# Performance work log

Measured on AMD Instinct MI355X. Metric: run time of the kernel, lower is better.

Reference implementation:

```python
"""Bidirectional hybrid encoder trunk: DEPTH parallel-head-group layers.

Each layer: sandwich RMSNorm around ONE mixer sub-layer in which a single combined
input projection feeds three parallel head groups (2-D neighbourhood attention,
chunked gMLP spatial gating, Conformer convolution module). Each group is
multiplied by its own SiLU gate path, the groups are concatenated and passed
through ONE output projection.

Inputs:  x (BATCH, SEQ, D_MODEL) float32 plus per-layer parameters stacked on a
         leading DEPTH axis.
Output:  (BATCH, SEQ, D_MODEL)
"""
import jax, jax.numpy as jnp
from jax import lax
import numpy as np

D_MODEL = 2048
BATCH = 4
SEQ = 2048
DEPTH = 2

GRID_W = 64
WIN_H_MAX = 8
WIN_W = 16
A_HEAD_DIM = 128
D_A = D_MODEL // 2
A_HEADS = D_A // A_HEAD_DIM
CHUNK = 128
D_B = D_MODEL // 4
B_GROUPS = 4
B_GROUP_DIM = D_B // B_GROUPS
D_C = D_MODEL // 4
CONV_W = 31
D_MIX = D_A + D_B + D_C
SPLIT_SIZES = [D_A] * 4 + [D_B] * 3 + [D_C] * 3
D_IN = sum(SPLIT_SIZES)
EPS = 1e-6


def rms_norm(x, g):
    xf = x.astype(jnp.float32)
    y = xf * lax.rsqrt(jnp.mean(xf * xf, axis=-1, keepdims=True) + EPS)
    return (y * g.astype(jnp.float32)).astype(x.dtype)


def layer_norm(x, g, b):
    xf = x.astype(jnp.float32)
    mu = jnp.mean(xf, axis=-1, keepdims=True)
    xc = xf - mu
    var = jnp.mean(xc * xc, axis=-1, keepdims=True)
    y = xc * lax.rsqrt(var + EPS) * g.astype(jnp.float32) + b.astype(jnp.float32)
    return y.astype(x.dtype)


def neighbourhood_attention(q, k, v, rpb):
    """q,k,v: (B, T, D_A); rpb: (A_HEADS, 2*WIN_H_MAX-1, 2*WIN_W-1). Returns (B, T, D_A)."""
    bsz, t, _ = q.shape
    rows = t // GRID_W
    kh = min(WIN_H_MAX, rows)

    def to_grid(z):
        return z.reshape(bsz, rows, GRID_W, A_HEADS, A_HEAD_DIM).transpose(0, 3, 1, 2, 4)

    qg = to_grid(q) * (A_HEAD_DIM ** -0.5)
    kg = to_grid(k)
    vg = to_grid(v)
    cols = np.arange(GRID_W)
    col_start = np.clip(cols - WIN_W // 2, 0, GRID_W - WIN_W)
    col_idx = col_start[:, None] + np.arange(WIN_W)[None, :]
    dc = col_idx - cols[:, None] + (WIN_W - 1)
    rpb_f = rpb.astype(jnp.float32)

    def one_row(r):
        rs = jnp.clip(r - kh // 2, 0, rows - kh)
        k_rows = lax.dynamic_slice_in_dim(kg, rs, kh, axis=2)
        v_rows = lax.dynamic_slice_in_dim(vg, rs, kh, axis=2)
        k_win = k_rows[:, :, :, col_idx, :]
        v_win = v_rows[:, :, :, col_idx, :]
        q_row = lax.dynamic_index_in_dim(qg, r, axis=2, keepdims=False)
        s = jnp.einsum('bhwd,bhiwjd->bhwij', q_row, k_win).astype(jnp.float32)
        dr = rs + jnp.arange(kh) - r + (WIN_H_MAX - 1)
        bias = rpb_f[:, dr][:, :, dc].transpose(0, 2, 1, 3)
        s = s + bias[None]
        p = jax.nn.softmax(s.reshape(bsz, A_HEADS, GRID_W, kh * WIN_W), axis=-1)
        p = p.reshape(bsz, A_HEADS, GRID_W, kh, WIN_W).astype(v.dtype)
        return jnp.einsum('bhwij,bhiwjd->bhwd', p, v_win)

    out = lax.map(one_row, jnp.arange(rows))
    return out.transpose(1, 0, 3, 2, 4).reshape(bsz, t, D_A)


def spatial_gating(u, v, ln_g, ln_b, w_s, b_s):
    """gMLP spatial gating unit over chunks of CHUNK positions. u,v: (B,T,D_B)."""
    bsz, t, _ = u.shape
    u = jax.nn.gelu(u, approximate=False)
    v = layer_norm(jax.nn.gelu(v, approximate=False), ln_g, ln_b)
    vc = v.reshape(bsz, t // CHUNK, CHUNK, B_GROUPS, B_GROUP_DIM)
    s = jnp.einsum('gts,bnsgc->bntgc', w_s, vc) + b_s.T[None, None, :, :, None]
    return u * s.reshape(bsz, t, D_B)


def conformer_conv(a, b, conv_w, conv_b, ln_g, ln_b, pw_w, pw_b):
    """GLU -> centred depthwise conv (width CONV_W) -> channel norm -> swish -> pointwise."""
    h = a * jax.nn.sigmoid(b)
    h = lax.conv_general_dilated(
        h, conv_w, window_strides=(1,), padding=[(CONV_W // 2, CONV_W // 2)],
        dimension_numbers=('NWC', 'WIO', 'NWC'), feature_group_count=D_C) + conv_b
    h = jax.nn.silu(layer_norm(h, ln_g, ln_b))
    return h @ pw_w + pw_b


def setup_inputs(seed: int = 0) -> dict:
    key = jax.random.key(seed)
    ks = jax.random.split(key, 16)
    f32 = jnp.float32
    nrm = lambda k, shape, s: jax.random.normal(k, shape, f32) * s
    return {
        'x': nrm(ks[0], (BATCH, SEQ, D_MODEL), 1.0),
        'pre_norm_g': 1.0 + nrm(ks[1], (DEPTH, D_MODEL), 0.02),
        'w_in': nrm(ks[2], (DEPTH, D_MODEL, D_IN), D_MODEL ** -0.5),
        'attn_rpb': nrm(ks[3], (DEPTH, A_HEADS, 2 * WIN_H_MAX - 1, 2 * WIN_W - 1), 0.1),
        'sgu_ln_g': 1.0 + nrm(ks[4], (DEPTH, D_B), 0.02),
        'sgu_ln_b': nrm(ks[5], (DEPTH, D_B), 0.01),
        'sgu_w': nrm(ks[6], (DEPTH, B_GROUPS, CHUNK, CHUNK), CHUNK ** -0.5),
        'sgu_b': 1.0 + nrm(ks[7], (DEPTH, B_GROUPS, CHUNK), 0.01),
        'conv_w': nrm(ks[8], (DEPTH, CONV_W, 1, D_C), CONV_W ** -0.5),
        'conv_b': nrm(ks[9], (DEPTH, D_C), 0.01),
        'conv_ln_g': 1.0 + nrm(ks[10], (DEPTH, D_C), 0.02),
        'conv_ln_b': nrm(ks[11], (DEPTH, D_C), 0.01),
        'conv_pw_w': nrm(ks[12], (DEPTH, D_C, D_C), D_C ** -0.5),
        'conv_pw_b': nrm(ks[13], (DEPTH, D_C), 0.01),
        'w_out': nrm(ks[14], (DEPTH, D_MIX, D_MODEL), D_MIX ** -0.5),
        'post_norm_g': 1.0 + nrm(ks[15], (DEPTH, D_MODEL), 0.02),
    }


def reference(x, pre_norm_g, w_in, attn_rpb, sgu_ln_g, sgu_ln_b, sgu_w, sgu_b,
              conv_w, conv_b, conv_ln_g, conv_ln_b, conv_pw_w, conv_pw_b,
              w_out, post_norm_g):
    offsets = np.cumsum(SPLIT_SIZES)[:-1].tolist()
    for l in range(DEPTH):
        h = rms_norm(x, pre_norm_g[l])
        z = h @ w_in[l]
        q, k, v, g_a, u_b, v_b, g_b, a_c, b_c, g_c = jnp.split(z, offsets, axis=-1)
        y_a = neighbourhood_attention(q, k, v, attn_rpb[l]) * jax.nn.silu(g_a)
        y_b = spatial_gating(u_b, v_b, sgu_ln_g[l], sgu_ln_b[l], sgu_w[l], sgu_b[l]) * jax.nn.silu(g_b)
        y_c = conformer_conv(a_c, b_c, conv_w[l], conv_b[l], conv_ln_g[l], conv_ln_b[l],
                             conv_pw_w[l], conv_pw_b[l]) * jax.nn.silu(g_c)
        y = jnp.concatenate([y_a, y_b, y_c], axis=-1) @ w_out[l]
        x = x + rms_norm(y, post_norm_g[l])
    return x
```

## Files before the change

### kernel.hip

```cpp
#include <hip/hip_runtime.h>
#include <hip/hip_cooperative_groups.h>
#include <cstdio>
namespace cg = cooperative_groups;

#define LAS __attribute__((address_space(3)))
typedef unsigned short bf16_t;
typedef short bf16x8 __attribute__((ext_vector_type(8)));
typedef float f32x4 __attribute__((ext_vector_type(4)));
typedef float f32x2 __attribute__((ext_vector_type(2)));
typedef unsigned u32x4 __attribute__((ext_vector_type(4)));
typedef unsigned u32x2 __attribute__((ext_vector_type(2)));

constexpr int DM = 2048, NB = 4, SEQ = 2048, MTOK = NB * SEQ, DEPTH = 2;
constexpr int DIN = 7168, DMIX = 2048;
constexpr int OFF_Q = 0, OFF_K = 1024, OFF_V = 2048, OFF_GA = 3072, OFF_UB = 4096, OFF_VB = 4608, OFF_GB = 5120, OFF_AC = 5632, OFF_BC = 6144, OFF_GC = 6656;
constexpr float EPS = 1e-6f;

constexpr size_t MiB = 1u << 20;
constexpr size_t WS_WIN = 0;
constexpr size_t WS_WOUT = 56 * MiB;
constexpr size_t WS_PW = 72 * MiB;
constexpr size_t WS_SGW = 73 * MiB;
constexpr size_t WS_SSQ = 74 * MiB;
constexpr size_t WS_CTL = 75 * MiB;
constexpr size_t CTL_BYTES = 16384;
constexpr size_t WS_H = 76 * MiB;
constexpr size_t WS_Z = 108 * MiB;
constexpr size_t WS_VT = 220 * MiB;
constexpr size_t WS_YC = 236 * MiB;
constexpr size_t WS_Y = 268 * MiB;
constexpr size_t WS_X1 = 332 * MiB;
constexpr size_t WS_END = 396 * MiB;

constexpr int LDS_BYTES = 147456;

__device__ __forceinline__ unsigned cvt_pk_bf16(float lo, float hi) { unsigned r; asm volatile("v_cvt_pk_bf16_f32 %0, %1, %2" : "=v"(r) : "v"(lo), "v"(hi)); return r; }
__device__ __forceinline__ float bf_lo(unsigned w) { return __uint_as_float(w << 16); }
__device__ __forceinline__ float bf_hi(unsigned w) { return __uint_as_float(w & 0xffff0000u); }
__device__ __forceinline__ float wave_sum(float v) {
#pragma unroll
    for (int o = 1; o < 64; o <<= 1) v += __shfl_xor(v, o);
    return v;
}
__device__ __forceinline__ float gelu_f(float v) { return 0.5f * v * (1.0f + erff(v * 0.70710678118f)); }
__device__ __forceinline__ float sigmoid_f(float v) { return 1.0f / (1.0f + __expf(-v)); }
__device__ __forceinline__ float silu_f(float v) { return v / (1.0f + __expf(-v)); }
#define LDS_WAIT() asm volatile("s_waitcnt lgkmcnt(0)" ::: "memory")

namespace pg8 {
constexpr int BM = 256, BK = 64, HALF = 128, HTB = HALF * BK * 2, STAGE_BYTES = 8 * HTB, NXCD = 8, WGM = 8;
__device__ __forceinline__ int lds_byte(int r, int c) { const int st = (r >> 4) * 2 + (c >> 5), rr = r & 15, cc = c & 31, ob = rr * 64 + cc * 2; return st * 1024 + (ob ^ (((ob >> 9) & 1) << 5)); }
__device__ __forceinline__ void stage_rc(int b, int& R, int& C) { const int st = b / 1024, sb = b % 1024, swz = sb ^ (((sb >> 9) & 1) << 5); R = (st >> 1) * 16 + swz / 64; C = (st & 1) * 32 + (swz % 64) / 2; }
__device__ __forceinline__ int perm32(int rho) { const int n = rho >> 4, i = rho & 15; return 8 * (i >> 2) + 4 * n + (i & 3); }

struct Unit { int pm, pn; };
struct Gemm { const bf16_t* A; const bf16_t* Bt; int M, N, K; };

struct StaticOrder {
    int nM, nN, nwg, G, c, skip_from, skip;
    __device__ void init(int M, int N, int G_, int c_, int skip_from_, int skip_) { nM = M / BM; nN = N / BM; nwg = nM * nN; G = G_; c = c_; skip_from = skip_from_; skip = skip_; }
    __device__ bool next(int i, Unit& u) const {
        const long L = (long)i * G + c; if (L >= nwg) return false;
        int wgid = (int)L; { const int q = nwg / NXCD, r = nwg % NXCD, xcd = wgid % NXCD, off = wgid / NXCD; wgid = (xcd < r ? xcd * (q + 1) : r * (q + 1) + (xcd - r) * q) + off; }
        const int nig = WGM * nN, gid = wgid / nig, fm = gid * WGM, gsz = (nM - fm) < WGM ? (nM - fm) : WGM;
        u.pm = fm + ((wgid % nig) % gsz); u.pn = (wgid % nig) / gsz;
        if (u.pn >= skip_from) u.pn += skip;
        return true;
    }
    __device__ __forceinline__ void a_ready(const Unit&) const {}
    __device__ __forceinline__ void done(const Unit&) const {}
};

struct EpiBf16 {
    static constexpr bool PERM = true;
    bf16_t* O; int ldc;
    __device__ __forceinline__ void operator()(const f32x4 (&acc)[2][2][4][2], const Unit& u, int wr, int wc, int fr, int fq) const {
        const int row0 = u.pm * BM + wr * 64 + fr; const int col0 = u.pn * BM + wc * 32 + 8 * fq;
#pragma unroll
        for (int ai = 0; ai < 2; ++ai)
// ... 134 lines not shown
        *(u32x4*)(WT + (size_t)(n0 + n) * K + k0 + 8 * c) = o; }
    LDS_WAIT(); asm volatile("" ::: "memory");
}

template <bool HAS_Y, bool WRITE_X, bool WRITE_H>
__device__ __forceinline__ void row_update(const float* xrow, const float* yrow, const float* ssq_row, const float* gpost, const float* gpre, float* xout, bf16_t* hout, int lane) {
    f32x4 v[8];
    const f32x4* xr = (const f32x4*)xrow + lane;
#pragma unroll
    for (int j = 0; j < 8; ++j) v[j] = xr[64 * j];
    if (HAS_Y) {
        float s = ssq_row[lane & 31];
#pragma unroll
        for (int o = 1; o < 32; o <<= 1) s += __shfl_xor(s, o);
        const float rstd = 1.0f / sqrtf(s * (1.0f / DM) + EPS);
        const f32x4* yr = (const f32x4*)yrow + lane; const f32x4* gp = (const f32x4*)gpost + lane;
#pragma unroll
        for (int j = 0; j < 8; ++j) { const f32x4 y = yr[64 * j], g = gp[64 * j]; v[j] = v[j] + (y * rstd) * g; }
    }
    if (WRITE_X) { f32x4* xo = (f32x4*)xout + lane;
#pragma unroll
        for (int j = 0; j < 8; ++j) xo[64 * j] = v[j]; }
    if (WRITE_H) {
        float s2 = 0.f;
#pragma unroll
        for (int j = 0; j < 8; ++j) s2 += (v[j][0] * v[j][0] + v[j][1] * v[j][1]) + (v[j][2] * v[j][2] + v[j][3] * v[j][3]);
        const float rstd2 = 1.0f / sqrtf(wave_sum(s2) * (1.0f / DM) + EPS);
        const f32x4* gq = (const f32x4*)gpre + lane; u32x2* ho = (u32x2*)hout + lane;
#pragma unroll
        for (int j = 0; j < 8; ++j) { const f32x4 g = gq[64 * j]; u32x2 w; w.x = cvt_pk_bf16(v[j][0] * rstd2 * g[0], v[j][1] * rstd2 * g[1]); w.y = cvt_pk_bf16(v[j][2] * rstd2 * g[2], v[j][3] * rstd2 * g[3]); ho[64 * j] = w; }
    }
}

__device__ __forceinline__ void attn_wave_item(const bf16_t* Z, const bf16_t* VT, const float* rpb, bf16_t* YC, int b, int h, int r, int j, int lane) {
    const int fr = lane & 15, fq = lane >> 4;
    const int rs = min(max(r - 4, 0), 24);
    const int kc0 = (j == 0) ? 0 : (j == 1) ? 8 : (j == 2) ? 24 : 32;
    const int w = j * 16 + fr;
    const int tokq = b * SEQ + r * 64 + w;
    const int cs = min(max(w - 8, 0), 48);
    bf16x8 qf[4];
    { const bf16_t* qp = Z + (size_t)tokq * DIN + OFF_Q + h * 128 + 32 * fq;
#pragma unroll
      for (int s = 0; s < 4; ++s) qf[s] = *(const bf16x8*)(qp + 8 * s); }
    f32x4 sacc[8][2];
    const int kcl = 8 * (fr >> 2) + (fr & 3);
#pragma unroll
    for (int i = 0; i < 8; ++i)
#pragma unroll
        for (int hf = 0; hf < 2; ++hf) {
            const int tok = b * SEQ + (rs + i) * 64 + kc0 + kcl + 4 * hf;
            const bf16_t* kp = Z + (size_t)tok * DIN + OFF_K + h * 128 + 32 * fq;
            f32x4 a = (f32x4){0.f, 0.f, 0.f, 0.f};
#pragma unroll
            for (int s = 0; s < 4; ++s) a = __builtin_amdgcn_mfma_f32_16x16x32_bf16(*(const bf16x8*)(kp + 8 * s), qf[s], a, 0, 0, 0);
            sacc[i][hf] = a;
        }
    const float scale = 0.08838834764831845f;
    const float* rp = rpb + h * (15 * 31);
    float mx = -1e30f;
#pragma unroll
    for (int i = 0; i < 8; ++i) {
        const int dr = rs + i - r + 7;
#pragma unroll
        for (int hf = 0; hf < 2; ++hf)
#pragma unroll
            for (int rg = 0; rg < 4; ++rg) {
                const int kc = kc0 + 8 * fq + 4 * hf + rg;
                const bool valid = (kc >= cs) && (kc < cs + 16);
                const int dc = min(max(kc - w + 15, 0), 30);
                const float sv = sacc[i][hf][rg] * scale + rp[dr * 31 + dc];
                sacc[i][hf][rg] = valid ? sv : -1e30f;
                mx = fmaxf(mx, sacc[i][hf][rg]);
            }
    }
    mx = fmaxf(mx, __shfl_xor(mx, 16)); mx = fmaxf(mx, __shfl_xor(mx, 32));
    float sum = 0.f;
    bf16x8 pf[8];
#pragma unroll
    for (int i = 0; i < 8; ++i) {
        float pv[8];
#pragma unroll
        for (int hf = 0; hf < 2; ++hf)
#pragma unroll
            for (int rg = 0; rg < 4; ++rg) { const float sv = sacc[i][hf][rg]; const float pe = (sv > -1e29f) ? __expf(sv - mx) : 0.f; pv[hf * 4 + rg] = pe; sum += pe; }
        u32x4 pk; pk.x = cvt_pk_bf16(pv[0], pv[1]); pk.y = cvt_pk_bf16(pv[2], pv[3]); pk.z = cvt_pk_bf16(pv[4], pv[5]); pk.w = cvt_pk_bf16(pv[6], pv[7]);
        pf[i] = __builtin_bit_cast(bf16x8, pk);
    }
    sum += __shfl_xor(sum, 16); sum += __shfl_xor(sum, 32);
    const float inv = 1.0f / sum;
    f32x4 oacc[8];
#pragma unroll
    for (int dt = 0; dt < 8; ++dt) oacc[dt] = (f32x4){0.f, 0.f, 0.f, 0.f};
#pragma unroll
    for (int i = 0; i < 8; ++i) {
        const bf16_t* vp = VT + (size_t)(h * 128 + fr) * MTOK + b * SEQ + (rs + i) * 64 + kc0 + 8 * fq;
#pragma unroll
        for (int dt = 0; dt < 8; ++dt) oacc[dt] = __builtin_amdgcn_mfma_f32_16x16x32_bf16(*(const bf16x8*)(vp + (size_t)(16 * dt) * MTOK), pf[i], oacc[dt], 0, 0, 0);
    }
    const bf16_t* gp = Z + (size_t)tokq * DIN + OFF_GA + h * 128 + 4 * fq;
    bf16_t* op = YC + (size_t)tokq * DMIX + h * 128 + 4 * fq;
#pragma unroll
    for (int dt = 0; dt < 8; ++dt) {
        const u32x2 gw = *(const u32x2*)(gp + 16 * dt);
        const float g0 = silu_f(bf_lo(gw.x)), g1 = silu_f(bf_hi(gw.x)), g2 = silu_f(bf_lo(gw.y)), g3 = silu_f(bf_hi(gw.y));
        u32x2 o; o.x = cvt_pk_bf16(oacc[dt][0] * inv * g0, oacc[dt][1] * inv * g1); o.y = cvt_pk_bf16(oacc[dt][2] * inv * g2, oacc[dt][3] * inv * g3);
        *(u32x2*)(op + 16 * dt) = o;
    }
}

constexpr int SGU_ROWB = 272;
__device__ __forceinline__ void sgu_item(LAS unsigned char* lds, const bf16_t* Z, const bf16_t* SGW, const float* ln_g, const float* ln_b, const float* b_s, bf16_t* YC, int item, int wid, int lane) {
    const int g = item & 3, bn = item >> 2;
    const int tk0 = bn * 128;
    const int fr = lane & 15, fq = lane >> 4;
    float lg[8], lb[8];
    { const f32x4* gp4 = (const f32x4*)(ln_g + 8 * lane); const f32x4* bp4 = (const f32x4*)(ln_b + 8 * lane); const f32x4 a0 = gp4[0], a1 = gp4[1], c0 = bp4[0], c1 = bp4[1];
      lg[0] = a0[0]; lg[1] = a0[1]; lg[2] = a0[2]; lg[3] = a0[3]; lg[4] = a1[0]; lg[5] = a1[1]; lg[6] = a1[2]; lg[7] = a1[3];
      lb[0] = c0[0]; lb[1] = c0[1]; lb[2] = c0[2]; lb[3] = c0[3]; lb[4] = c1[0]; lb[5] = c1[1]; lb[6] = c1[2]; lb[7] = c1[3]; }
    for (int it = 0; it < 16; ++it) {
        const int s = 16 * wid + it;
        const u32x4 raw = *(const u32x4*)(Z + (size_t)(tk0 + s) * DIN + OFF_VB + 8 * lane);
        float x[8]; x[0] = bf_lo(raw.x); x[1] = bf_hi(raw.x); x[2] = bf_lo(raw.y); x[3] = bf_hi(raw.y); x[4] = bf_lo(raw.z); x[5] = bf_hi(raw.z); x[6] = bf_lo(raw.w); x[7] = bf_hi(raw.w);
        float sm = 0.f;
#pragma unroll
        for (int e = 0; e < 8; ++e) { x[e] = gelu_f(x[e]); sm += x[e]; }
        const float mean = wave_sum(sm) * (1.0f / 512.0f);
        float sq = 0.f;
#pragma unroll
        for (int e = 0; e < 8; ++e) { x[e] -= mean; sq += x[e] * x[e]; }
        const float rstd = 1.0f / sqrtf(wave_sum(sq) * (1.0f / 512.0f) + EPS);
        if ((lane >> 4) == g) {
            const int cl = 8 * (lane & 15);
#pragma unroll
            for (int e = 0; e < 8; ++e) { const float y = x[e] * rstd * lg[e] + lb[e]; *(LAS bf16_t*)(lds + (cl + e) * SGU_ROWB + s * 2) = (bf16_t)(cvt_pk_bf16(y, 0.f) & 0xffffu); }
        }
    }
    __syncthreads();
    bf16x8 wf[4];
    { const bf16_t* wp = SGW + (size_t)(g * 128 + 16 * wid + fr) * 128 + 8 * fq;
#pragma unroll
      for (int ks = 0; ks < 4; ++ks) wf[ks] = *(const bf16x8*)(wp + 32 * ks); }
    f32x4 acc[8];
#pragma unroll
    for (int ct = 0; ct < 8; ++ct) {
        f32x4 a = (f32x4){0.f, 0.f, 0.f, 0.f};
#pragma unroll
        for (int ks = 0; ks < 4; ++ks) { const bf16x8 vf = *(const LAS bf16x8*)(lds + (16 * ct + fr) * SGU_ROWB + (32 * ks + 8 * fq) * 2); a = __builtin_amdgcn_mfma_f32_16x16x32_bf16(vf, wf[ks], a, 0, 0, 0); }
        acc[ct] = a;
    }
    const int t = 16 * wid + fr, tok = tk0 + t;
    const float bs = b_s[g * 128 + t];
    const bf16_t* zr = Z + (size_t)tok * DIN + g * 128 + 4 * fq;
    bf16_t* op = YC + (size_t)tok * DMIX + 1024 + g * 128 + 4 * fq;
#pragma unroll
    for (int ct = 0; ct < 8; ++ct) {
        const u32x2 uw = *(const u32x2*)(zr + OFF_UB + 16 * ct), gw = *(const u32x2*)(zr + OFF_GB + 16 * ct);
        const float u0 = gelu_f(bf_lo(uw.x)), u1 = gelu_f(bf_hi(uw.x)), u2 = gelu_f(bf_lo(uw.y)), u3 = gelu_f(bf_hi(uw.y));
        const float g0 = silu_f(bf_lo(gw.x)), g1 = silu_f(bf_hi(gw.x)), g2 = silu_f(bf_lo(gw.y)), g3 = silu_f(bf_hi(gw.y));
        u32x2 o; o.x = cvt_pk_bf16(u0 * (acc[ct][0] + bs) * g0, u1 * (acc[ct][1] + bs) * g1); o.y = cvt_pk_bf16(u2 * (acc[ct][2] + bs) * g2, u3 * (acc[ct][3] + bs) * g3);
        *(u32x2*)(op + 16 * ct) = o;
    }
    __syncthreads();
}

constexpr int CV_G_OFF = 0, CV_G_ROWS = 62, CV_C_OFF = 63488, CV_A_ROWB = 1040;
__device__ __forceinline__ void conv_item(LAS unsigned char* lds, const bf16_t* Z, const bf16_t* PWT, const float* cw, const float* cb, const float* ln_g, const float* ln_b, const float* pwb, bf16_t* YC, int item, int tid, int wid, int lane) {
    const int b = item >> 6, t0 = (item & 63) * 32;
    const int fr = lane & 15, fq = lane >> 4;
    for (int wk = tid; wk < CV_G_ROWS * 64; wk += 512) {
        const int tt = wk >> 6, c8 = (wk & 63) * 8, p = t0 - 15 + tt;
        u32x4 o = (u32x4){0u, 0u, 0u, 0u};
        if (p >= 0 && p < SEQ) {
            const bf16_t* zr = Z + (size_t)(b * SEQ + p) * DIN + c8;
            const u32x4 av = *(const u32x4*)(zr + OFF_AC), bv = *(const u32x4*)(zr + OFF_BC);
            o.x = cvt_pk_bf16(bf_lo(av.x) * sigmoid_f(bf_lo(bv.x)), bf_hi(av.x) * sigmoid_f(bf_hi(bv.x)));
            o.y = cvt_pk_bf16(bf_lo(av.y) * sigmoid_f(bf_lo(bv.y)), bf_hi(av.y) * sigmoid_f(bf_hi(bv.y)));
            o.z = cvt_pk_bf16(bf_lo(av.z) * sigmoid_f(bf_lo(bv.z)), bf_hi(av.z) * sigmoid_f(bf_hi(bv.z)));
            o.w = cvt_pk_bf16(bf_lo(av.w) * sigmoid_f(bf_lo(bv.w)), bf_hi(av.w) * sigmoid_f(bf_hi(bv.w)));
        }
        *(LAS u32x4*)(lds + CV_G_OFF + tt * 1024 + c8 * 2) = o;
    }
    __syncthreads();
    {
        const int cp = tid & 255, th = tid >> 8;
        float w0[31], w1[31];
#pragma unroll
        for (int jj = 0; jj < 31; ++jj) { const f32x2 wv = *(const f32x2*)(cw + jj * 512 + 2 * cp); w0[jj] = wv[0]; w1[jj] = wv[1]; }
        const f32x2 bias = *(const f32x2*)(cb + 2 * cp);
        float a0[16], a1[16];
#pragma unroll
        for (int o = 0; o < 16; ++o) { a0[o] = bias[0]; a1[o] = bias[1]; }
#pragma unroll
        for (int tl = 0; tl < 46; ++tl) {
            const unsigned gv = *(const LAS unsigned*)(lds + CV_G_OFF + (16 * th + tl) * 1024 + cp * 4);
            const float h0 = bf_lo(gv), h1 = bf_hi(gv);
#pragma unroll
            for (int o = 0; o < 16; ++o) { const int jj = tl - o; if (jj >= 0 && jj <= 30) { a0[o] += h0 * w0[jj]; a1[o] += h1 * w1[jj]; } }
        }
#pragma unroll
        for (int o = 0; o < 16; ++o) *(LAS f32x2*)(lds + CV_C_OFF + (16 * th + o) * 2048 + cp * 8) = (f32x2){a0[o], a1[o]};
    }
    __syncthreads();
    {
        const f32x4 g0 = *(const f32x4*)(ln_g + 8 * lane), g1 = *(const f32x4*)(ln_g + 8 * lane + 4), b0 = *(const f32x4*)(ln_b + 8 * lane), b1 = *(const f32x4*)(ln_b + 8 * lane + 4);
#pragma unroll
        for (int q = 0; q < 4; ++q) {
            const int t = 4 * wid + q;
            f32x4 x0 = *(const LAS f32x4*)(lds + CV_C_OFF + t * 2048 + lane * 32), x1 = *(const LAS f32x4*)(lds + CV_C_OFF + t * 2048 + lane * 32 + 16);
            const float mean = wave_sum((x0[0] + x0[1]) + (x0[2] + x0[3]) + (x1[0] + x1[1]) + (x1[2] + x1[3])) * (1.0f / 512.0f);
            x0 = x0 - mean; x1 = x1 - mean;
            const float var = wave_sum((x0[0] * x0[0] + x0[1] * x0[1]) + (x0[2] * x0[2] + x0[3] * x0[3]) + (x1[0] * x1[0] + x1[1] * x1[1]) + (x1[2] * x1[2] + x1[3] * x1[3])) * (1.0f / 512.0f);
            const float rstd = 1.0f / sqrtf(var + EPS);
            const f32x4 y0 = x0 * rstd * g0 + b0, y1 = x1 * rstd * g1 + b1;
            u32x4 o; o.x = cvt_pk_bf16(silu_f(y0[0]), silu_f(y0[1])); o.y = cvt_pk_bf16(silu_f(y0[2]), silu_f(y0[3])); o.z = cvt_pk_bf16(silu_f(y1[0]), silu_f(y1[1])); o.w = cvt_pk_bf16(silu_f(y1[2]), silu_f(y1[3]));
            *(LAS u32x4*)(lds + t * CV_A_ROWB + lane * 16) = o;
        }
    }
    __syncthreads();
    {
        f32x4 acc[4][2];
#pragma unroll
        for (int nt = 0; nt < 4; ++nt) { acc[nt][0] = (f32x4){0.f, 0.f, 0.f, 0.f}; acc[nt][1] = (f32x4){0.f, 0.f, 0.f, 0.f}; }
        const bf16_t* pw = PWT + (size_t)(64 * wid + fr) * 512 + 8 * fq;
#pragma unroll 4
        for (int ks = 0; ks < 16; ++ks) {
            bf16x8 af[2];
#pragma unroll
            for (int tt = 0; tt < 2; ++tt) af[tt] = *(const LAS bf16x8*)(lds + (16 * tt + fr) * CV_A_ROWB + (32 * ks + 8 * fq) * 2);
#pragma unroll
            for (int nt = 0; nt < 4; ++nt) { const bf16x8 pf = *(const bf16x8*)(pw + (size_t)(16 * nt) * 512 + 32 * ks);
                acc[nt][0] = __builtin_amdgcn_mfma_f32_16x16x32_bf16(pf, af[0], acc[nt][0], 0, 0, 0);
                acc[nt][1] = __builtin_amdgcn_mfma_f32_16x16x32_bf16(pf, af[1], acc[nt][1], 0, 0, 0); }
        }
#pragma unroll
        for (int tt = 0; tt < 2; ++tt) {
            const int tok = b * SEQ + t0 + 16 * tt + fr;
#pragma unroll
            for (int nt = 0; nt < 4; ++nt) {
                const int n4 = 64 * wid + 16 * nt + 4 * fq;
                const f32x4 pb = *(const f32x4*)(pwb + n4);
                const u32x2 gw = *(const u32x2*)(Z + (size_t)tok * DIN + OFF_GC + n4);
                const float g0 = silu_f(bf_lo(gw.x)), g1 = silu_f(bf_hi(gw.x)), g2 = silu_f(bf_lo(gw.y)), g3 = silu_f(bf_hi(gw.y));
                u32x2 o; o.x = cvt_pk_bf16((acc[nt][tt][0] + pb[0]) * g0, (acc[nt][tt][1] + pb[1]) * g1); o.y = cvt_pk_bf16((acc[nt][tt][2] + pb[2]) * g2, (acc[nt][tt][3] + pb[3]) * g3);
                *(u32x2*)(YC + (size_t)tok * DMIX + 1536 + n4) = o;
            }
        }
    }
    __syncthreads();
}

#define XB_TMO      128
#define XB_XCNT(j)  (256  + 64 * (j))
#define XB_XSUB(j)  (1280 + 64 * (j))
#define XB_XGEN(j)  (2304 + 64 * (j))
#define XB_TOP      3328
#define XB_TOPGEN   3392
#define XCD_BAR_WORDS 3456
#define XB_SPIN_CAP (1u << 18)

__device__ __forceinline__ unsigned xb_ld(unsigned* p)              { return __hip_atomic_load(p, __ATOMIC_RELAXED, __HIP_MEMORY_SCOPE_AGENT); }
__device__ __forceinline__ unsigned xb_add(unsigned* p, unsigned v) { return __hip_atomic_fetch_add(p, v, __ATOMIC_RELAXED, __HIP_MEMORY_SCOPE_AGENT); }
__device__ __forceinline__ unsigned xb_xcc_id() { return (unsigned)__builtin_amdgcn_s_getreg((3 << 11) | 20) & 0xFu; }
#define XB_SPIN(cond, bar) do { unsigned _sp = 0; while (cond) { __builtin_amdgcn_s_sleep(1); \
    if ((++_sp & 255u) == 0u) { if (xb_ld(&(bar)[XB_TMO])) break; if (_sp > XB_SPIN_CAP) { atomicAdd(&(bar)[XB_TMO], 1u); break; } } } } while (0)

struct XcdBarrier {
    unsigned* bar; unsigned x;
    volatile LAS unsigned* st;
};

__device__ __forceinline__ XcdBarrier xcd_barrier_post(unsigned* bar, volatile LAS unsigned* st) {
    XcdBarrier b; b.bar = bar; b.x = xb_xcc_id(); b.st = st;
    if (threadIdx.x == 0) (void)xb_add(&bar[XB_XCNT(b.x)], 1u);
    return b;
}
__device__ __forceinline__ void xcd_barrier_complete(unsigned* bar, unsigned x, unsigned& nloc, unsigned& nx) {
    const unsigned G = gridDim.x * gridDim.y * gridDim.z;
    unsigned sum, cnt, mine, sp = 0u;
    for (;;) {
        sum = 0u; cnt = 0u; mine = 0u;
#pragma unroll
// ... 61 lines not shown
        constexpr int I_IN = (DM / 64) * (DIN / 32), I_OUT = (DMIX / 64) * (DM / 32), I_PW = (512 / 64) * (512 / 32);
        constexpr int NITEMS = 2 * (I_IN + I_OUT + I_PW);
        for (int it = gw; it < NITEMS; it += NGW) {
            int r = it;
            if (r < 2 * I_IN) { const int l = r / I_IN; p0_transpose_item(w_in + (size_t)l * DM * DIN, DM, DIN, WinT + (size_t)l * DIN * DM, scr, r % I_IN, lane); continue; } r -= 2 * I_IN;
            if (r < 2 * I_OUT) { const int l = r / I_OUT; p0_transpose_item(w_out + (size_t)l * DMIX * DM, DMIX, DM, WoutT + (size_t)l * DM * DMIX, scr, r % I_OUT, lane); continue; } r -= 2 * I_OUT;
            { const int l = r / I_PW; p0_transpose_item(conv_pw_w + (size_t)l * 512 * 512, 512, 512, PwT + (size_t)l * 512 * 512, scr, r % I_PW, lane); }
        }
        for (int i = gw * 64 + lane; i < 2 * 4 * 128 * 128 / 2; i += NGW * 64) { const f32x2 v = *(const f32x2*)(sgu_w + 2 * (size_t)i); ((unsigned*)SgW)[i] = cvt_pk_bf16(v[0], v[1]); }
        for (int m = gw; m < MTOK; m += NGW) row_update<false, false, true>(x + (size_t)m * DM, nullptr, nullptr, nullptr, pre_g, nullptr, H + (size_t)m * DM, lane);
    }
    GRID_BAR();

#pragma unroll 1
    for (int l = 0; l < DEPTH; ++l) {
        const float* xin = (l == 0) ? x : X1;
        float* xout = (l == DEPTH - 1) ? p.out : X1;
        {
            const bf16_t* W = WinT + (size_t)l * DIN * DM;
            { pg8::Gemm g{H, W, MTOK, DIN - 1024, DM}; pg8::StaticOrder S; S.init(MTOK, DIN - 1024, G, bx, 8, 4); pg8::EpiBf16 E{Z, DIN};
              pg8::gemm_phase<pg8::EpiBf16, pg8::StaticOrder>(lds, g, S, E); }
            { pg8::Gemm g{W + (size_t)OFF_V * DM, H, 1024, MTOK, DM}; pg8::StaticOrder S; S.init(1024, MTOK, G, bx, 1 << 30, 0); pg8::EpiBf16 E{VT, MTOK};
              pg8::gemm_phase<pg8::EpiBf16, pg8::StaticOrder>(lds, g, S, E); }
        }
        GRID_BAR();
        {
            { FRESH_IDS();
            for (int it = bx; it < 256; it += G)
                conv_item(lds, Z, PwT + (size_t)l * 512 * 512, conv_w + (size_t)l * 31 * 512, conv_b + l * 512, conv_ln_g + l * 512, conv_ln_b + l * 512, conv_pw_b + l * 512, YC, it, tid, wid, lane); }
            { FRESH_IDS();
            for (int it = bx; it < 256; it += G)
                sgu_item(lds, Z, SgW + (size_t)l * 4 * 128 * 128, sgu_ln_g + l * 512, sgu_ln_b + l * 512, sgu_b + l * 512, YC, it, wid, lane); }
            { FRESH_IDS();
            for (int wi = gw; wi < NB * 8 * 32 * 4; wi += NGW) {
                const int j = wi & 3, r = (wi >> 2) & 31, h = (wi >> 7) & 7, b = wi >> 10;
                attn_wave_item(Z, VT, rpb + (size_t)l * 8 * 15 * 31, YC, b, h, r, j, lane);
            } }
        }
        GRID_BAR();
        {
            pg8::Gemm g{YC, WoutT + (size_t)l * DM * DMIX, MTOK, DM, DMIX}; pg8::StaticOrder S; S.init(MTOK, DM, G, bx, 1 << 30, 0); pg8::EpiF32Ssq E{Y, DM, SSQ};
            pg8::gemm_phase<pg8::EpiF32Ssq, pg8::StaticOrder>(lds, g, S, E);
        }
        GRID_BAR();
        if (l == 0) {
            FRESH_IDS();
            for (int m = gw; m < MTOK; m += NGW)
                row_update<true, true, true>(xin + (size_t)m * DM, Y + (size_t)m * DM, SSQ + (size_t)m * 32, post_g + l * DM, pre_g + (l + 1) * DM, xout + (size_t)m * DM, H + (size_t)m * DM, lane);
            GRID_BAR();
        } else {
            FRESH_IDS();
            for (int m = gw; m < MTOK; m += NGW)
                row_update<true, true, false>(xin + (size_t)m * DM, Y + (size_t)m * DM, SSQ + (size_t)m * 32, post_g + l * DM, nullptr, xout + (size_t)m * DM, nullptr, lane);
        }
    }
}

extern "C" void kernel_launch(void* const* d_in, const int* in_sizes, int n_in, void* d_out, int out_size, void* d_ws, size_t ws_size, hipStream_t stream) {
    static int grid_blocks = 0;
    if (grid_blocks == 0) {
        if (n_in != 16 || ws_size < WS_END) { fprintf(stderr, "kernel_launch: unexpected n_in %d / ws_size %zu\n", n_in, ws_size); grid_blocks = -1; return; }
        int dev = 0, cus = 0, per_cu = 0;
        hipGetDevice(&dev);
        hipDeviceGetAttribute(&cus, hipDeviceAttributeMultiprocessorCount, dev);
        if (hipFuncSetAttribute((const void*)fwd_megakernel, hipFuncAttributeMaxDynamicSharedMemorySize, LDS_BYTES) != hipSuccess) fprintf(stderr, "kernel_launch: hipFuncSetAttribute failed\n");
        if (hipOccupancyMaxActiveBlocksPerMultiprocessor(&per_cu, (const void*)fwd_megakernel, 512, LDS_BYTES) != hipSuccess || per_cu < 1) { fprintf(stderr, "kernel_launch: occupancy query says %d\n", per_cu); per_cu = 1; }
        (void)hipGetLastError();
        grid_blocks = cus * 1;
    }
// ... 10 lines not shown
```

Before: 1.097 ms.

## Software-pipeline global loads in attention, SGU and conv items; cheaper activations; rpb in LDS

Attention K and V fragment loads are double-buffered in registers around MFMA blocks, with scheduling barriers to keep loads ahead of compute. The SGU and conv paths batch their row loads and wave reductions across several rows, and prefetch gate and weight fragments before they are used. GELU moves from erff to a polynomial approximation, sigmoid, SiLU and the softmax divide use a hardware reciprocal, and the relative-position bias is staged into LDS. The aim is to hide global memory latency, at the cost of more register pressure and slightly less accurate activations.

```diff
diff --git a/kernel.hip b/kernel.hip
--- a/kernel.hip
+++ b/kernel.hip
@@ -42,9 +42,15 @@
     for (int o = 1; o < 64; o <<= 1) v += __shfl_xor(v, o);
     return v;
 }
-__device__ __forceinline__ float gelu_f(float v) { return 0.5f * v * (1.0f + erff(v * 0.70710678118f)); }
-__device__ __forceinline__ float sigmoid_f(float v) { return 1.0f / (1.0f + __expf(-v)); }
-__device__ __forceinline__ float silu_f(float v) { return v / (1.0f + __expf(-v)); }
+__device__ __forceinline__ float gelu_f(float v) {
+    const float av = fabsf(v), t = __builtin_amdgcn_rcpf(av * 0.2316418882f + 1.0f);
+    float q = t * 0.5307027145f + (-0.7265760135f); q = q * t + 0.7107068705f; q = q * t + (-0.142248368f); q = q * t + 0.127414796f; q = q * t;
+    const float e = __builtin_amdgcn_exp2f((v * v) * (-0.72134752044f));
+    const float m = v * (q * e);
+    return v < 0.f ? m : v - m;
+}
+__device__ __forceinline__ float sigmoid_f(float v) { return __builtin_amdgcn_rcpf(1.0f + __expf(-v)); }
+__device__ __forceinline__ float silu_f(float v) { return v * __builtin_amdgcn_rcpf(1.0f + __expf(-v)); }
 #define LDS_WAIT() asm volatile("s_waitcnt lgkmcnt(0)" ::: "memory")
 
 namespace pg8 {
@@ -245,7 +251,8 @@
     }
 }
 
-__device__ __forceinline__ void attn_wave_item(const bf16_t* Z, const bf16_t* VT, const float* rpb, bf16_t* YC, int b, int h, int r, int j, int lane) {
+#define SCHED_BAR() __builtin_amdgcn_sched_barrier(0)
+__device__ __forceinline__ void attn_wave_item(const bf16_t* Z, const bf16_t* VT, const LAS float* rpbl, bf16_t* YC, int b, int h, int r, int j, int lane) {
     const int fr = lane & 15, fq = lane >> 4;
     const int rs = min(max(r - 4, 0), 24);
     const int kc0 = (j == 0) ? 0 : (j == 1) ? 8 : (j == 2) ? 24 : 32;
@@ -253,24 +260,40 @@
     const int tokq = b * SEQ + r * 64 + w;
     const int cs = min(max(w - 8, 0), 48);
     bf16x8 qf[4];
-    { const bf16_t* qp = Z + (size_t)tokq * DIN + OFF_Q + h * 128 + 32 * fq;
-#pragma unroll
-      for (int s = 0; s < 4; ++s) qf[s] = *(const bf16x8*)(qp + 8 * s); }
+    { const bf16_t* qp = Z + (size_t)tokq * DIN + OFF_Q + h * 128 + 8 * fq;
+#pragma unroll
+      for (int s = 0; s < 4; ++s) qf[s] = *(const bf16x8*)(qp + 32 * s); }
+    const int kcl = 8 * (fr >> 2) + (fr & 3);
+    const bf16_t* kbase = Z + (size_t)(b * SEQ + rs * 64 + kc0 + kcl) * DIN + OFF_K + h * 128 + 8 * fq;
+    bf16x8 kb[2][16];
+#define ATT_LOADK(buf, bt) do { _Pragma("unroll") for (int ii = 0; ii < 2; ++ii) _Pragma("unroll") for (int hf = 0; hf < 2; ++hf) _Pragma("unroll") for (int s = 0; s < 4; ++s) \
+        kb[buf][(ii * 2 + hf) * 4 + s] = *(const bf16x8*)(kbase + (size_t)((2 * (bt) + ii) * 64 + 4 * hf) * DIN + 32 * s); } while (0)
     f32x4 sacc[8][2];
-    const int kcl = 8 * (fr >> 2) + (fr & 3);
-#pragma unroll
-    for (int i = 0; i < 8; ++i)
-#pragma unroll
-        for (int hf = 0; hf < 2; ++hf) {
-            const int tok = b * SEQ + (rs + i) * 64 + kc0 + kcl + 4 * hf;
-            const bf16_t* kp = Z + (size_t)tok * DIN + OFF_K + h * 128 + 32 * fq;
-            f32x4 a = (f32x4){0.f, 0.f, 0.f, 0.f};
-#pragma unroll
-            for (int s = 0; s < 4; ++s) a = __builtin_amdgcn_mfma_f32_16x16x32_bf16(*(const bf16x8*)(kp + 8 * s), qf[s], a, 0, 0, 0);
-            sacc[i][hf] = a;
-        }
+    ATT_LOADK(0, 0);
+#pragma unroll
+    for (int bt = 0; bt < 4; ++bt) {
+        if (bt < 3) ATT_LOADK((bt + 1) & 1, bt + 1);
+        SCHED_BAR();
+#pragma unroll
+        for (int ii = 0; ii < 2; ++ii)
+#pragma unroll
+            for (int hf = 0; hf < 2; ++hf) {
+                f32x4 a = (f32x4){0.f, 0.f, 0.f, 0.f};
+#pragma unroll
+                for (int s = 0; s < 4; ++s) a = __builtin_amdgcn_mfma_f32_16x16x32_bf16(kb[bt & 1][(ii * 2 + hf) * 4 + s], qf[s], a, 0, 0, 0);
+                sacc[2 * bt + ii][hf] = a;
+            }
+        SCHED_BAR();
+    }
+#undef ATT_LOADK
+    const bf16_t* vbase = VT + (size_t)(h * 128 + fr) * MTOK + b * SEQ + rs * 64 + kc0 + 8 * fq;
+    bf16x8 vb[2][16];
+#define ATT_LOADV(buf, bt) do { _Pragma("unroll") for (int ii = 0; ii < 2; ++ii) _Pragma("unroll") for (int dt = 0; dt < 8; ++dt) \
+        vb[buf][ii * 8 + dt] = *(const bf16x8*)(vbase + (size_t)(16 * dt) * MTOK + (2 * (bt) + ii) * 64); } while (0)
+    ATT_LOADV(0, 0);
+    SCHED_BAR();
     const float scale = 0.08838834764831845f;
-    const float* rp = rpb + h * (15 * 31);
+    const LAS float* rp = rpbl + h * (15 * 31);
     float mx = -1e30f;
 #pragma unroll
     for (int i = 0; i < 8; ++i) {
@@ -301,21 +324,31 @@
         pf[i] = __builtin_bit_cast(bf16x8, pk);
     }
     sum += __shfl_xor(sum, 16); sum += __shfl_xor(sum, 32);
-    const float inv = 1.0f / sum;
+    const float inv = __builtin_amdgcn_rcpf(sum);
     f32x4 oacc[8];
 #pragma unroll
     for (int dt = 0; dt < 8; ++dt) oacc[dt] = (f32x4){0.f, 0.f, 0.f, 0.f};
-#pragma unroll
-    for (int i = 0; i < 8; ++i) {
-        const bf16_t* vp = VT + (size_t)(h * 128 + fr) * MTOK + b * SEQ + (rs + i) * 64 + kc0 + 8 * fq;
-#pragma unroll
-        for (int dt = 0; dt < 8; ++dt) oacc[dt] = __builtin_amdgcn_mfma_f32_16x16x32_bf16(*(const bf16x8*)(vp + (size_t)(16 * dt) * MTOK), pf[i], oacc[dt], 0, 0, 0);
-    }
     const bf16_t* gp = Z + (size_t)tokq * DIN + OFF_GA + h * 128 + 4 * fq;
+    u32x2 gwv[8];
+#pragma unroll
+    for (int bt = 0; bt < 4; ++bt) {
+        if (bt < 3) ATT_LOADV((bt + 1) & 1, bt + 1);
+        else {
+#pragma unroll
+            for (int dt = 0; dt < 8; ++dt) gwv[dt] = *(const u32x2*)(gp + 16 * dt);
+        }
+        SCHED_BAR();
+#pragma unroll
+        for (int ii = 0; ii < 2; ++ii)
+#pragma unroll
+            for (int dt = 0; dt < 8; ++dt) oacc[dt] = __builtin_amdgcn_mfma_f32_16x16x32_bf16(vb[bt & 1][ii * 8 + dt], pf[2 * bt + ii], oacc[dt], 0, 0, 0);
+        SCHED_BAR();
+    }
+#undef ATT_LOADV
     bf16_t* op = YC + (size_t)tokq * DMIX + h * 128 + 4 * fq;
 #pragma unroll
     for (int dt = 0; dt < 8; ++dt) {
-        const u32x2 gw = *(const u32x2*)(gp + 16 * dt);
+        const u32x2 gw = gwv[dt];
         const float g0 = silu_f(bf_lo(gw.x)), g1 = silu_f(bf_hi(gw.x)), g2 = silu_f(bf_lo(gw.y)), g3 = silu_f(bf_hi(gw.y));
         u32x2 o; o.x = cvt_pk_bf16(oacc[dt][0] * inv * g0, oacc[dt][1] * inv * g1); o.y = cvt_pk_bf16(oacc[dt][2] * inv * g2, oacc[dt][3] * inv * g3);
         *(u32x2*)(op + 16 * dt) = o;
@@ -331,29 +364,54 @@
     { const f32x4* gp4 = (const f32x4*)(ln_g + 8 * lane); const f32x4* bp4 = (const f32x4*)(ln_b + 8 * lane); const f32x4 a0 = gp4[0], a1 = gp4[1], c0 = bp4[0], c1 = bp4[1];
       lg[0] = a0[0]; lg[1] = a0[1]; lg[2] = a0[2]; lg[3] = a0[3]; lg[4] = a1[0]; lg[5] = a1[1]; lg[6] = a1[2]; lg[7] = a1[3];
       lb[0] = c0[0]; lb[1] = c0[1]; lb[2] = c0[2]; lb[3] = c0[3]; lb[4] = c1[0]; lb[5] = c1[1]; lb[6] = c1[2]; lb[7] = c1[3]; }
-    for (int it = 0; it < 16; ++it) {
-        const int s = 16 * wid + it;
-        const u32x4 raw = *(const u32x4*)(Z + (size_t)(tk0 + s) * DIN + OFF_VB + 8 * lane);
-        float x[8]; x[0] = bf_lo(raw.x); x[1] = bf_hi(raw.x); x[2] = bf_lo(raw.y); x[3] = bf_hi(raw.y); x[4] = bf_lo(raw.z); x[5] = bf_hi(raw.z); x[6] = bf_lo(raw.w); x[7] = bf_hi(raw.w);
-        float sm = 0.f;
-#pragma unroll
-        for (int e = 0; e < 8; ++e) { x[e] = gelu_f(x[e]); sm += x[e]; }
-        const float mean = wave_sum(sm) * (1.0f / 512.0f);
-        float sq = 0.f;
-#pragma unroll
-        for (int e = 0; e < 8; ++e) { x[e] -= mean; sq += x[e] * x[e]; }
-        const float rstd = 1.0f / sqrtf(wave_sum(sq) * (1.0f / 512.0f) + EPS);
+#pragma unroll 1
+    for (int hb = 0; hb < 2; ++hb) {
+        u32x4 raw[8];
+#pragma unroll
+        for (int q = 0; q < 8; ++q) raw[q] = *(const u32x4*)(Z + (size_t)(tk0 + 16 * wid + 8 * hb + q) * DIN + OFF_VB + 8 * lane);
+        SCHED_BAR();
+        float x[8][8], sm[8];
+#pragma unroll
+        for (int q = 0; q < 8; ++q) {
+            x[q][0] = bf_lo(raw[q].x); x[q][1] = bf_hi(raw[q].x); x[q][2] = bf_lo(raw[q].y); x[q][3] = bf_hi(raw[q].y); x[q][4] = bf_lo(raw[q].z); x[q][5] = bf_hi(raw[q].z); x[q][6] = bf_lo(raw[q].w); x[q][7] = bf_hi(raw[q].w);
+            float a = 0.f;
+#pragma unroll
+            for (int e = 0; e < 8; ++e) { x[q][e] = gelu_f(x[q][e]); a += x[q][e]; }
+            sm[q] = a;
+        }
+#pragma unroll
+        for (int o = 1; o < 64; o <<= 1)
+#pragma unroll
+            for (int q = 0; q < 8; ++q) sm[q] += __shfl_xor(sm[q], o);
+        float sq[8];
+#pragma unroll
+        for (int q = 0; q < 8; ++q) { const float mean = sm[q] * (1.0f / 512.0f); float a = 0.f;
+#pragma unroll
+            for (int e = 0; e < 8; ++e) { x[q][e] -= mean; a += x[q][e] * x[q][e]; }
+            sq[q] = a; }
+#pragma unroll
+        for (int o = 1; o < 64; o <<= 1)
+#pragma unroll
+            for (int q = 0; q < 8; ++q) sq[q] += __shfl_xor(sq[q], o);
         if ((lane >> 4) == g) {
             const int cl = 8 * (lane & 15);
 #pragma unroll
-            for (int e = 0; e < 8; ++e) { const float y = x[e] * rstd * lg[e] + lb[e]; *(LAS bf16_t*)(lds + (cl + e) * SGU_ROWB + s * 2) = (bf16_t)(cvt_pk_bf16(y, 0.f) & 0xffffu); }
-        }
-    }
-    __syncthreads();
+            for (int q = 0; q < 8; ++q) { const float rstd = 1.0f / sqrtf(sq[q] * (1.0f / 512.0f) + EPS); const int s = 16 * wid + 8 * hb + q;
+#pragma unroll
+                for (int e = 0; e < 8; ++e) { const float y = x[q][e] * rstd * lg[e] + lb[e]; *(LAS bf16_t*)(lds + (cl + e) * SGU_ROWB + s * 2) = (bf16_t)(cvt_pk_bf16(y, 0.f) & 0xffffu); } }
+        }
+    }
+    const int t = 16 * wid + fr, tok = tk0 + t;
+    const bf16_t* zr = Z + (size_t)tok * DIN + g * 128 + 4 * fq;
+    u32x2 uwv[8], gwv[8];
+#pragma unroll
+    for (int ct = 0; ct < 8; ++ct) { uwv[ct] = *(const u32x2*)(zr + OFF_UB + 16 * ct); gwv[ct] = *(const u32x2*)(zr + OFF_GB + 16 * ct); }
+    const float bs = b_s[g * 128 + t];
     bf16x8 wf[4];
     { const bf16_t* wp = SGW + (size_t)(g * 128 + 16 * wid + fr) * 128 + 8 * fq;
 #pragma unroll
       for (int ks = 0; ks < 4; ++ks) wf[ks] = *(const bf16x8*)(wp + 32 * ks); }
+    __syncthreads();
     f32x4 acc[8];
 #pragma unroll
     for (int ct = 0; ct < 8; ++ct) {
@@ -362,13 +420,10 @@
         for (int ks = 0; ks < 4; ++ks) { const bf16x8 vf = *(const LAS bf16x8*)(lds + (16 * ct + fr) * SGU_ROWB + (32 * ks + 8 * fq) * 2); a = __builtin_amdgcn_mfma_f32_16x16x32_bf16(vf, wf[ks], a, 0, 0, 0); }
         acc[ct] = a;
     }
-    const int t = 16 * wid + fr, tok = tk0 + t;
-    const float bs = b_s[g * 128 + t];
-    const bf16_t* zr = Z + (size_t)tok * DIN + g * 128 + 4 * fq;
     bf16_t* op = YC + (size_t)tok * DMIX + 1024 + g * 128 + 4 * fq;
 #pragma unroll
     for (int ct = 0; ct < 8; ++ct) {
-        const u32x2 uw = *(const u32x2*)(zr + OFF_UB + 16 * ct), gw = *(const u32x2*)(zr + OFF_GB + 16 * ct);
+        const u32x2 uw = uwv[ct], gw = gwv[ct];
         const float u0 = gelu_f(bf_lo(uw.x)), u1 = gelu_f(bf_hi(uw.x)), u2 = gelu_f(bf_lo(uw.y)), u3 = gelu_f(bf_hi(uw.y));
         const float g0 = silu_f(bf_lo(gw.x)), g1 = silu_f(bf_hi(gw.x)), g2 = silu_f(bf_lo(gw.y)), g3 = silu_f(bf_hi(gw.y));
         u32x2 o; o.x = cvt_pk_bf16(u0 * (acc[ct][0] + bs) * g0, u1 * (acc[ct][1] + bs) * g1); o.y = cvt_pk_bf16(u2 * (acc[ct][2] + bs) * g2, u3 * (acc[ct][3] + bs) * g3);
@@ -378,23 +433,32 @@
 }
 
 constexpr int CV_G_OFF = 0, CV_G_ROWS = 62, CV_C_OFF = 63488, CV_A_ROWB = 1040;
+__device__ __forceinline__ unsigned glu_pk(unsigned a, unsigned b) { return cvt_pk_bf16(bf_lo(a) * sigmoid_f(bf_lo(b)), bf_hi(a) * sigmoid_f(bf_hi(b))); }
 __device__ __forceinline__ void conv_item(LAS unsigned char* lds, const bf16_t* Z, const bf16_t* PWT, const float* cw, const float* cb, const float* ln_g, const float* ln_b, const float* pwb, bf16_t* YC, int item, int tid, int wid, int lane) {
     const int b = item >> 6, t0 = (item & 63) * 32;
-    const int fr = lane & 15, fq = lane >> 4;
-    for (int wk = tid; wk < CV_G_ROWS * 64; wk += 512) {
-        const int tt = wk >> 6, c8 = (wk & 63) * 8, p = t0 - 15 + tt;
-        u32x4 o = (u32x4){0u, 0u, 0u, 0u};
-        if (p >= 0 && p < SEQ) {
-            const bf16_t* zr = Z + (size_t)(b * SEQ + p) * DIN + c8;
-            const u32x4 av = *(const u32x4*)(zr + OFF_AC), bv = *(const u32x4*)(zr + OFF_BC);
-            o.x = cvt_pk_bf16(bf_lo(av.x) * sigmoid_f(bf_lo(bv.x)), bf_hi(av.x) * sigmoid_f(bf_hi(bv.x)));
-            o.y = cvt_pk_bf16(bf_lo(av.y) * sigmoid_f(bf_lo(bv.y)), bf_hi(av.y) * sigmoid_f(bf_hi(bv.y)));
-            o.z = cvt_pk_bf16(bf_lo(av.z) * sigmoid_f(bf_lo(bv.z)), bf_hi(av.z) * sigmoid_f(bf_hi(bv.z)));
-            o.w = cvt_pk_bf16(bf_lo(av.w) * sigmoid_f(bf_lo(bv.w)), bf_hi(av.w) * sigmoid_f(bf_hi(bv.w)));
-        }
-        *(LAS u32x4*)(lds + CV_G_OFF + tt * 1024 + c8 * 2) = o;
-    }
-    __syncthreads();
+#define REOPAQUE() do { asm volatile("" : "+v"(tid)); lane = tid & 63; fr = lane & 15; fq = lane >> 4; } while (0)
+    int fr, fq;
+    REOPAQUE();
+#pragma unroll 1
+    for (int ps = 0; ps < 2; ++ps) {
+        u32x4 av[4], bv[4]; bool ok[4];
+#pragma unroll
+        for (int q = 0; q < 4; ++q) {
+            const int wk = tid + 512 * (4 * ps + q), tt = wk >> 6, c8 = (wk & 63) * 8, pp = t0 - 15 + tt;
+            ok[q] = (tt < CV_G_ROWS) && (pp >= 0) && (pp < SEQ);
+            av[q] = (u32x4){0u, 0u, 0u, 0u}; bv[q] = (u32x4){0u, 0u, 0u, 0u};
+            if (ok[q]) { const bf16_t* zr = Z + (size_t)(b * SEQ + pp) * DIN + c8; av[q] = *(const u32x4*)(zr + OFF_AC); bv[q] = *(const u32x4*)(zr + OFF_BC); }
+        }
+        SCHED_BAR();
+#pragma unroll
+        for (int q = 0; q < 4; ++q) {
+            const int wk = tid + 512 * (4 * ps + q), tt = wk >> 6, c8 = (wk & 63) * 8;
+            u32x4 o; o.x = glu_pk(av[q].x, bv[q].x); o.y = glu_pk(av[q].y, bv[q].y); o.z = glu_pk(av[q].z, bv[q].z); o.w = glu_pk(av[q].w, bv[q].w);
+            if (tt < CV_G_ROWS) *(LAS u32x4*)(lds + CV_G_OFF + tt * 1024 + c8 * 2) = o;
+        }
+    }
+    __syncthreads();
+    REOPAQUE();
     {
         const int cp = tid & 255, th = tid >> 8;
         float w0[31], w1[31];
@@ -415,45 +479,71 @@
         for (int o = 0; o < 16; ++o) *(LAS f32x2*)(lds + CV_C_OFF + (16 * th + o) * 2048 + cp * 8) = (f32x2){a0[o], a1[o]};
     }
     __syncthreads();
+    REOPAQUE();
+    const bf16_t* pw = PWT + (size_t)(64 * wid + fr) * 512 + 8 * fq;
+    bf16x8 pfb[2][4];
+#pragma unroll
+    for (int nt = 0; nt < 4; ++nt) pfb[0][nt] = *(const bf16x8*)(pw + (size_t)(16 * nt) * 512);
     {
         const f32x4 g0 = *(const f32x4*)(ln_g + 8 * lane), g1 = *(const f32x4*)(ln_g + 8 * lane + 4), b0 = *(const f32x4*)(ln_b + 8 * lane), b1 = *(const f32x4*)(ln_b + 8 * lane + 4);
-#pragma unroll
-        for (int q = 0; q < 4; ++q) {
-            const int t = 4 * wid + q;
-            f32x4 x0 = *(const LAS f32x4*)(lds + CV_C_OFF + t * 2048 + lane * 32), x1 = *(const LAS f32x4*)(lds + CV_C_OFF + t * 2048 + lane * 32 + 16);
-            const float mean = wave_sum((x0[0] + x0[1]) + (x0[2] + x0[3]) + (x1[0] + x1[1]) + (x1[2] + x1[3])) * (1.0f / 512.0f);
-            x0 = x0 - mean; x1 = x1 - mean;
-            const float var = wave_sum((x0[0] * x0[0] + x0[1] * x0[1]) + (x0[2] * x0[2] + x0[3] * x0[3]) + (x1[0] * x1[0] + x1[1] * x1[1]) + (x1[2] * x1[2] + x1[3] * x1[3])) * (1.0f / 512.0f);
-            const float rstd = 1.0f / sqrtf(var + EPS);
-            const f32x4 y0 = x0 * rstd * g0 + b0, y1 = x1 * rstd * g1 + b1;
+        f32x4 x0[4], x1[4]; float sm[4], sq[4];
+#pragma unroll
+        for (int q = 0; q < 4; ++q) { const int t = 4 * wid + q;
+            x0[q] = *(const LAS f32x4*)(lds + CV_C_OFF + t * 2048 + lane * 32); x1[q] = *(const LAS f32x4*)(lds + CV_C_OFF + t * 2048 + lane * 32 + 16);
+            sm[q] = (x0[q][0] + x0[q][1]) + (x0[q][2] + x0[q][3]) + (x1[q][0] + x1[q][1]) + (x1[q][2] + x1[q][3]); }
+#pragma unroll
+        for (int o = 1; o < 64; o <<= 1)
+#pragma unroll
+            for (int q = 0; q < 4; ++q) sm[q] += __shfl_xor(sm[q], o);
+#pragma unroll
+        for (int q = 0; q < 4; ++q) { const float mean = sm[q] * (1.0f / 512.0f); x0[q] = x0[q] - mean; x1[q] = x1[q] - mean;
+            sq[q] = (x0[q][0] * x0[q][0] + x0[q][1] * x0[q][1]) + (x0[q][2] * x0[q][2] + x0[q][3] * x0[q][3]) + (x1[q][0] * x1[q][0] + x1[q][1] * x1[q][1]) + (x1[q][2] * x1[q][2] + x1[q][3] * x1[q][3]); }
+#pragma unroll
+        for (int o = 1; o < 64; o <<= 1)
+#pragma unroll
+            for (int q = 0; q < 4; ++q) sq[q] += __shfl_xor(sq[q], o);
+#pragma unroll
+        for (int q = 0; q < 4; ++q) { const int t = 4 * wid + q;
+            const float rstd = 1.0f / sqrtf(sq[q] * (1.0f / 512.0f) + EPS);
+            const f32x4 y0 = x0[q] * rstd * g0 + b0, y1 = x1[q] * rstd * g1 + b1;
             u32x4 o; o.x = cvt_pk_bf16(silu_f(y0[0]), silu_f(y0[1])); o.y = cvt_pk_bf16(silu_f(y0[2]), silu_f(y0[3])); o.z = cvt_pk_bf16(silu_f(y1[0]), silu_f(y1[1])); o.w = cvt_pk_bf16(silu_f(y1[2]), silu_f(y1[3]));
-            *(LAS u32x4*)(lds + t * CV_A_ROWB + lane * 16) = o;
-        }
+            *(LAS u32x4*)(lds + t * CV_A_ROWB + lane * 16) = o; }
     }
     __syncthreads();
     {
         f32x4 acc[4][2];
 #pragma unroll
         for (int nt = 0; nt < 4; ++nt) { acc[nt][0] = (f32x4){0.f, 0.f, 0.f, 0.f}; acc[nt][1] = (f32x4){0.f, 0.f, 0.f, 0.f}; }
-        const bf16_t* pw = PWT + (size_t)(64 * wid + fr) * 512 + 8 * fq;
-#pragma unroll 4
+#pragma unroll
         for (int ks = 0; ks < 16; ++ks) {
+            if (ks < 15) {
+#pragma unroll
+                for (int nt = 0; nt < 4; ++nt) pfb[(ks + 1) & 1][nt] = *(const bf16x8*)(pw + (size_t)(16 * nt) * 512 + 32 * (ks + 1));
+            }
+            SCHED_BAR();
             bf16x8 af[2];
 #pragma unroll
             for (int tt = 0; tt < 2; ++tt) af[tt] = *(const LAS bf16x8*)(lds + (16 * tt + fr) * CV_A_ROWB + (32 * ks + 8 * fq) * 2);
 #pragma unroll
-            for (int nt = 0; nt < 4; ++nt) { const bf16x8 pf = *(const bf16x8*)(pw + (size_t)(16 * nt) * 512 + 32 * ks);
-                acc[nt][0] = __builtin_amdgcn_mfma_f32_16x16x32_bf16(pf, af[0], acc[nt][0], 0, 0, 0);
-                acc[nt][1] = __builtin_amdgcn_mfma_f32_16x16x32_bf16(pf, af[1], acc[nt][1], 0, 0, 0); }
-        }
+            for (int nt = 0; nt < 4; ++nt) {
+                acc[nt][0] = __builtin_amdgcn_mfma_f32_16x16x32_bf16(pfb[ks & 1][nt], af[0], acc[nt][0], 0, 0, 0);
+                acc[nt][1] = __builtin_amdgcn_mfma_f32_16x16x32_bf16(pfb[ks & 1][nt], af[1], acc[nt][1], 0, 0, 0); }
+            SCHED_BAR();
+        }
+        REOPAQUE();
+        u32x2 gwv[2][4]; f32x4 pbv[4];
+#pragma unroll
+        for (int nt = 0; nt < 4; ++nt) { const int n4 = 64 * wid + 16 * nt + 4 * fq; pbv[nt] = *(const f32x4*)(pwb + n4);
+#pragma unroll
+            for (int tt = 0; tt < 2; ++tt) gwv[tt][nt] = *(const u32x2*)(Z + (size_t)(b * SEQ + t0 + 16 * tt + fr) * DIN + OFF_GC + n4); }
+        SCHED_BAR();
 #pragma unroll
         for (int tt = 0; tt < 2; ++tt) {
             const int tok = b * SEQ + t0 + 16 * tt + fr;
 #pragma unroll
             for (int nt = 0; nt < 4; ++nt) {
                 const int n4 = 64 * wid + 16 * nt + 4 * fq;
-                const f32x4 pb = *(const f32x4*)(pwb + n4);
-                const u32x2 gw = *(const u32x2*)(Z + (size_t)tok * DIN + OFF_GC + n4);
+                const f32x4 pb = pbv[nt]; const u32x2 gw = gwv[tt][nt];
                 const float g0 = silu_f(bf_lo(gw.x)), g1 = silu_f(bf_hi(gw.x)), g2 = silu_f(bf_lo(gw.y)), g3 = silu_f(bf_hi(gw.y));
                 u32x2 o; o.x = cvt_pk_bf16((acc[nt][tt][0] + pb[0]) * g0, (acc[nt][tt][1] + pb[1]) * g1); o.y = cvt_pk_bf16((acc[nt][tt][2] + pb[2]) * g2, (acc[nt][tt][3] + pb[3]) * g3);
                 *(u32x2*)(YC + (size_t)tok * DMIX + 1536 + n4) = o;
@@ -461,6 +551,7 @@
         }
     }
     __syncthreads();
+#undef REOPAQUE
 }
 
 #define XB_TMO      128
@@ -588,9 +679,12 @@
             for (int it = bx; it < 256; it += G)
                 sgu_item(lds, Z, SgW + (size_t)l * 4 * 128 * 128, sgu_ln_g + l * 512, sgu_ln_b + l * 512, sgu_b + l * 512, YC, it, wid, lane); }
             { FRESH_IDS();
+            LAS float* rpbl = (LAS float*)lds;
+            for (int i = tid; i < 8 * 15 * 31; i += 512) rpbl[i] = rpb[(size_t)l * 8 * 15 * 31 + i];
+            __syncthreads();
             for (int wi = gw; wi < NB * 8 * 32 * 4; wi += NGW) {
                 const int j = wi & 3, r = (wi >> 2) & 31, h = (wi >> 7) & 7, b = wi >> 10;
-                attn_wave_item(Z, VT, rpb + (size_t)l * 8 * 15 * 31, YC, b, h, r, j, lane);
+                attn_wave_item(Z, VT, rpbl, YC, b, h, r, j, lane);
             } }
         }
         GRID_BAR();
```

New measurement: 1.026 ms. 1.07x faster.
